# Kernel optimization log

Hardware: AMD Instinct MI355X
Metric: run time of the kernel (lower is better)

The kernel has to match this reference:

```python
import jax, jax.numpy as jnp
from jax import lax

D_MODEL = 2048
BATCH = 1
SEQ = 8192
DEPTH = 2

GRID_W = 64
CTX_LEN = 256
HEAD_DIM = 128
N_HEADS = D_MODEL // HEAD_DIM
NA_HEADS = N_HEADS // 2
NA_WIN_H = 8
NA_WIN_W = 16
SW_HEADS = N_HEADS - NA_HEADS
SW_KV_HEADS = 2
SW_RADIUS = 128
GQA_HEADS = N_HEADS
GQA_KV_HEADS = 4
BLOCK = 128
D_FF = ((8 * D_MODEL // 3 + 255) // 256) * 256
MACARON_WEIGHT = 0.5
ROPE_THETA = 10000.0
EPS = 1e-6
NEG_INF = -1e30
N_MOD = 9
N_EVEN = (DEPTH + 1) // 2
N_ODD = DEPTH // 2
AB_IN = (NA_HEADS + SW_HEADS + 2 * NA_HEADS + 2 * SW_KV_HEADS) * HEAD_DIM
C_IN = (GQA_HEADS + 2 * GQA_KV_HEADS) * HEAD_DIM
ATTN_SCALE = HEAD_DIM ** -0.5


def rms_norm(x, g):
    xf = x.astype(jnp.float32)
    y = xf * lax.rsqrt(jnp.mean(xf * xf, axis=-1, keepdims=True) + EPS)
    return (y * g.astype(jnp.float32)).astype(x.dtype)


def modulate(x, g, shift, scale):
    return rms_norm(x, g) * (1 + scale) + shift


def heads(t, n):
    return t.reshape(t.shape[:-1] + (n, HEAD_DIM))


def swiglu(h, w_gate, w_up, w_down):
    return (jax.nn.silu(h @ w_gate) * (h @ w_up)) @ w_down


def axial_rope_tables(n_tokens):
    t = jnp.arange(n_tokens)
    row = (t // GRID_W).astype(jnp.float32)
    col = (t % GRID_W).astype(jnp.float32)
    axis_dim = HEAD_DIM // 2
    inv = ROPE_THETA ** (-jnp.arange(0, axis_dim, 2, dtype=jnp.float32) / axis_dim)
    ang = jnp.concatenate([row[:, None] * inv, col[:, None] * inv], axis=-1)
    return jnp.cos(ang), jnp.sin(ang)


def apply_rope(x, cos, sin):
    x1, x2 = jnp.split(x.astype(jnp.float32), 2, axis=-1)
    c = cos[None, :, None, :]
    s = sin[None, :, None, :]
    return jnp.concatenate([x1 * c - x2 * s, x1 * s + x2 * c], axis=-1).astype(x.dtype)


def ctx_self_attention(q, k, v, sink=None):
    B, L, Hq, d = q.shape
    Hk = k.shape[2]
    G = Hq // Hk
    qg = q.reshape(B, L, Hk, G, d)
    s = jnp.einsum('blkgd,bmkd->bkglm', qg, k).astype(jnp.float32) * ATTN_SCALE
    if sink is not None:
        sk = jnp.broadcast_to(sink.reshape(Hk, G)[None, :, :, None, None].astype(jnp.float32), s.shape[:-1] + (1,))
        s = jnp.concatenate([s, sk], axis=-1)
    p = jax.nn.softmax(s, axis=-1)[..., :L].astype(v.dtype)
    o = jnp.einsum('bkglm,bmkd->blkgd', p, v)
    return o.reshape(B, L, Hq * d)


def neighbourhood_attention(q, k, v, kc, vc, rel_bias):
    B, S, H, d = q.shape
    rows = S // GRID_W
    wh = min(NA_WIN_H, rows)
    ww = NA_WIN_W
    n_win = wh * ww
    col = jnp.arange(GRID_W)
    cs = jnp.clip(col - ww // 2, 0, GRID_W - ww)
    col_idx = cs[:, None] + jnp.arange(ww)[None, :]
    dc = col_idx - col[:, None]

    def row_block(r):
        rs = jnp.clip(r - wh // 2, 0, rows - wh)
        row_idx = rs + jnp.arange(wh)
        dr = row_idx - r
        tok = (row_idx[None, :, None] * GRID_W + col_idx[:, None, :]).reshape(GRID_W, n_win)
        kw = jnp.take(k, tok, axis=1)
        vw = jnp.take(v, tok, axis=1)
        qr = lax.dynamic_slice_in_dim(q, r * GRID_W, GRID_W, axis=1)
        bias = rel_bias[:, dr[None, :, None] + NA_WIN_H - 1, dc[:, None, :] + NA_WIN_W - 1]
        bias = bias.reshape(H, GRID_W, n_win).astype(jnp.float32)
        s_win = jnp.einsum('bqhd,bqnhd->bhqn', qr, kw).astype(jnp.float32) * ATTN_SCALE + bias[None]
        s_ctx = jnp.einsum('bqhd,bmhd->bhqm', qr, kc).astype(jnp.float32) * ATTN_SCALE
        p = jax.nn.softmax(jnp.concatenate([s_win, s_ctx], axis=-1), axis=-1).astype(v.dtype)
        return (jnp.einsum('bhqn,bqnhd->bqhd', p[..., :n_win], vw)
                + jnp.einsum('bhqm,bmhd->bqhd', p[..., n_win:], vc))

    out = lax.map(row_block, jnp.arange(rows))
    return out.transpose(1, 0, 2, 3, 4).reshape(B, S, H * d)


def sliding_window_attention(q, k, v, kc, vc, sink):
    B, S, Hq, d = q.shape
    Hk = k.shape[2]
    G = Hq // Hk
    L = kc.shape[1]
    nb = S // BLOCK
    pad = ((0, 0), (BLOCK, BLOCK), (0, 0), (0, 0))

    def bands(t):
        tp = jnp.pad(t, pad).reshape(B, nb + 2, BLOCK, Hk, d)
        return jnp.concatenate([tp[:, :-2], tp[:, 1:-1], tp[:, 2:]], axis=2)

    kb = bands(k)
    vb = bands(v)
    qb = q.reshape(B, nb, BLOCK, Hk, G, d)
    s_win = jnp.einsum('bnikgd,bnjkd->bnkgij', qb, kb).astype(jnp.float32) * ATTN_SCALE
    i = jnp.arange(BLOCK)[:, None]
    j = jnp.arange(3 * BLOCK)[None, :]
    rel = j - BLOCK - i
    kpos = jnp.arange(nb)[:, None] * BLOCK - BLOCK + jnp.arange(3 * BLOCK)[None, :]
    valid = (jnp.abs(rel) <= SW_RADIUS)[None] & ((kpos >= 0) & (kpos < S))[:, None, :]
    s_win = jnp.where(valid[None, :, None, None], s_win, NEG_INF)
    s_ctx = jnp.einsum('bnikgd,bmkd->bnkgim', qb, kc).astype(jnp.float32) * ATTN_SCALE
    s_sink = jnp.broadcast_to(sink.reshape(Hk, G)[None, None, :, :, None, None].astype(jnp.float32),
                              s_win.shape[:-1] + (1,))
    p = jax.nn.softmax(jnp.concatenate([s_win, s_ctx, s_sink], axis=-1), axis=-1).astype(v.dtype)
    nw = 3 * BLOCK
    o = (jnp.einsum('bnkgij,bnjkd->bnikgd', p[..., :nw], vb)
         + jnp.einsum('bnkgim,bmkd->bnikgd', p[..., nw:nw + L], vc))
    return o.reshape(B, S, Hq * d)


def dense_block_attention(q, k, v, kc, vc):
    B, S, Hq, d = q.shape
    Hk = k.shape[2]
    G = Hq // Hk
    nb = S // BLOCK
    kk = jnp.concatenate([k, kc], axis=1)
    vv = jnp.concatenate([v, vc], axis=1)
    qb = q.reshape(B, nb, BLOCK, Hk, G, d).transpose(1, 0, 2, 3, 4, 5)

    def blk(qi):
        s = jnp.einsum('bikgd,bjkd->bkgij', qi, kk).astype(jnp.float32) * ATTN_SCALE
        p = jax.nn.softmax(s, axis=-1).astype(vv.dtype)
        return jnp.einsum('bkgij,bjkd->bikgd', p, vv)

    o = lax.map(blk, qb)
    return o.transpose(1, 0, 2, 3, 4, 5).reshape(B, S, Hq * d)


def mixer_na_sw(h, hc, w_in, w_out, na_qg, na_kg, rel_bias, sw_qg, sw_kg, sink, cos, sin, with_ctx):
    qa_d = NA_HEADS * HEAD_DIM
    q_d = qa_d + SW_HEADS * HEAD_DIM
    kva = NA_HEADS * HEAD_DIM
    kvb = SW_KV_HEADS * HEAD_DIM

    def q_split(p):
        qa = rms_norm(heads(p[..., :qa_d], NA_HEADS), na_qg)
        qb = rms_norm(heads(p[..., qa_d:], SW_HEADS), sw_qg)
        return qa, qb

    def kv_split(p):
        ka = rms_norm(heads(p[..., :kva], NA_HEADS), na_kg)
        va = heads(p[..., kva:2 * kva], NA_HEADS)
        kb = rms_norm(heads(p[..., 2 * kva:2 * kva + kvb], SW_KV_HEADS), sw_kg)
        vb = heads(p[..., 2 * kva + kvb:], SW_KV_HEADS)
        return ka, va, kb, vb

    p = h @ w_in
    qa, qb = q_split(p[..., :q_d])
    ka, va, kb, vb = kv_split(p[..., q_d:])
    qb = apply_rope(qb, cos, sin)
    kb = apply_rope(kb, cos, sin)
    ka_c, va_c, kb_c, vb_c = kv_split(hc @ w_in[:, q_d:])
    o_a = neighbourhood_attention(qa, ka, va, ka_c, va_c, rel_bias)
    o_b = sliding_window_attention(qb, kb, vb, kb_c, vb_c, sink)
    out = jnp.concatenate([o_a, o_b], axis=-1) @ w_out
    out_c = None
    if with_ctx:
        qa_c, qb_c = q_split(hc @ w_in[:, :q_d])
        out_c = jnp.concatenate([ctx_self_attention(qa_c, ka_c, va_c),
                                 ctx_self_attention(qb_c, kb_c, vb_c, sink)], axis=-1) @ w_out
    return out, out_c


def mixer_gqa(h, hc, w_in, w_out, q_gain, k_gain, cos, sin, with_ctx):
    qd = GQA_HEADS * HEAD_DIM
    kd = GQA_KV_HEADS * HEAD_DIM
    p = h @ w_in
    q = apply_rope(rms_norm(heads(p[..., :qd], GQA_HEADS), q_gain), cos, sin)
    k = apply_rope(rms_norm(heads(p[..., qd:qd + kd], GQA_KV_HEADS), k_gain), cos, sin)
    v = heads(p[..., qd + kd:], GQA_KV_HEADS)
    pc = hc @ w_in[:, qd:]
    kc = rms_norm(heads(pc[..., :kd], GQA_KV_HEADS), k_gain)
    vc = heads(pc[..., kd:], GQA_KV_HEADS)
    out = dense_block_attention(q, k, v, kc, vc) @ w_out
    out_c = None
    if with_ctx:
        qc = rms_norm(heads(hc @ w_in[:, :qd], GQA_HEADS), q_gain)
        out_c = ctx_self_attention(qc, kc, vc) @ w_out
    return out, out_c


def setup_inputs(seed: int = 0) -> dict:
    key = jax.random.key(seed)
    ks = jax.random.split(key, 24)
    f32 = jnp.float32
    nrm = lambda k, shape, s: jax.random.normal(k, shape, f32) * s
    gain = lambda k, shape: 1.0 + 0.02 * jax.random.normal(k, shape, f32)
    return {
        'x': nrm(ks[0], (BATCH, SEQ, D_MODEL), 1.0),
        'c': nrm(ks[1], (BATCH, D_MODEL), 1.0),
        'ctx': nrm(ks[2], (BATCH, CTX_LEN, D_MODEL), 1.0),
        'c_ctx': nrm(ks[3], (D_MODEL,), 1.0),
        'adaln_w': nrm(ks[4], (DEPTH, D_MODEL, N_MOD * D_MODEL), 0.5 * D_MODEL ** -0.5),
        'adaln_b': nrm(ks[5], (DEPTH, N_MOD * D_MODEL), 0.02),
        'norm_g': gain(ks[6], (DEPTH, 3, D_MODEL)),
        'ffn_w_gate': nrm(ks[7], (DEPTH, 2, D_MODEL, D_FF), D_MODEL ** -0.5),
        'ffn_w_up': nrm(ks[8], (DEPTH, 2, D_MODEL, D_FF), D_MODEL ** -0.5),
        'ffn_w_down': nrm(ks[9], (DEPTH, 2, D_FF, D_MODEL), D_FF ** -0.5),
        'ab_w_in': nrm(ks[10], (N_EVEN, D_MODEL, AB_IN), D_MODEL ** -0.5),
        'ab_w_out': nrm(ks[11], (N_EVEN, N_HEADS * HEAD_DIM, D_MODEL), (N_HEADS * HEAD_DIM) ** -0.5),
        'na_q_gain': gain(ks[12], (N_EVEN, HEAD_DIM)),
        'na_k_gain': gain(ks[13], (N_EVEN, HEAD_DIM)),
        'na_rel_bias': nrm(ks[14], (N_EVEN, NA_HEADS, 2 * NA_WIN_H - 1, 2 * NA_WIN_W - 1), 0.1),
        'sw_q_gain': gain(ks[15], (N_EVEN, HEAD_DIM)),
        'sw_k_gain': gain(ks[16], (N_EVEN, HEAD_DIM)),
        'sw_sink': nrm(ks[17], (N_EVEN, SW_HEADS), 0.5),
        'gqa_w_in': nrm(ks[18], (N_ODD, D_MODEL, C_IN), D_MODEL ** -0.5),
        'gqa_w_out': nrm(ks[19], (N_ODD, GQA_HEADS * HEAD_DIM, D_MODEL), (GQA_HEADS * HEAD_DIM) ** -0.5),
        'gqa_q_gain': gain(ks[20], (N_ODD, HEAD_DIM)),
        'gqa_k_gain': gain(ks[21], (N_ODD, HEAD_DIM)),
    }


def reference(x, c, ctx, c_ctx, adaln_w, adaln_b, norm_g, ffn_w_gate, ffn_w_up, ffn_w_down,
              ab_w_in, ab_w_out, na_q_gain, na_k_gain, na_rel_bias, sw_q_gain, sw_k_gain, sw_sink,
              gqa_w_in, gqa_w_out, gqa_q_gain, gqa_k_gain):
    S = x.shape[1]
    cos, sin = axial_rope_tables(S)
    xc = ctx
    for i in range(DEPTH):
        with_ctx = i < DEPTH - 1
        m = [t[:, None, :] for t in jnp.split(jax.nn.silu(c) @ adaln_w[i] + adaln_b[i], N_MOD, axis=-1)]
        mc = jnp.split(jax.nn.silu(c_ctx) @ adaln_w[i] + adaln_b[i], N_MOD, axis=-1)
        wa = (ffn_w_gate[i, 0], ffn_w_up[i, 0], ffn_w_down[i, 0])
        x = x + MACARON_WEIGHT * m[2] * swiglu(modulate(x, norm_g[i, 0], m[0], m[1]), *wa)
        xc = xc + MACARON_WEIGHT * mc[2] * swiglu(modulate(xc, norm_g[i, 0], mc[0], mc[1]), *wa)
# ... rest of the reference not shown
```

## Files before the change

### kernel.hip

```cpp
#include <hip/hip_runtime.h>
#include <hip/hip_cooperative_groups.h>
#include <cstdio>
#include <cstdint>
namespace cg = cooperative_groups;

#ifndef MK_MULTI
#define MK_MULTI 0
#endif

constexpr int SEQ = 8192, CTXL = 256, MT = SEQ + CTXL, DM = 2048, FF = 5632, NMODV = 9 * DM;
constexpr int AB_IN = 4608, C_IN = 3072, GRIDW = 64;
constexpr float EPS = 1e-6f;
constexpr int NPHASE = 23;
constexpr int NSPLIT_DOWN = 22, NT_SPLIT_DOWN = 4;
constexpr int NSPLIT_OUT = 16, NT_SPLIT_OUT = 2;

constexpr size_t MiB = 1u << 20;
constexpr size_t WS_MOD = 0;
constexpr size_t WS_XC = 1 * MiB;
constexpr size_t WS_PART = 4 * MiB;
constexpr size_t WS_H = 52 * MiB;
constexpr size_t WS_O = 88 * MiB;
constexpr size_t WS_P = 124 * MiB;
constexpr size_t WS_A = 200 * MiB;
constexpr size_t WS_WGU = 292 * MiB;
constexpr size_t WS_WD = 468 * MiB;
constexpr size_t WS_WABIN = 556 * MiB;
constexpr size_t WS_WABOUT = 574 * MiB;
constexpr size_t WS_WGIN = 582 * MiB;
constexpr size_t WS_WGOUT = 594 * MiB;
constexpr size_t WS_END = 602 * MiB;
constexpr size_t WGU_ELEMS = (size_t)2 * FF * DM, WD_ELEMS = (size_t)DM * FF;

constexpr int LDS_BYTES = 143360;

typedef unsigned short bf16_t;
typedef short bf16x8 __attribute__((ext_vector_type(8)));
typedef short s16x4 __attribute__((ext_vector_type(4)));
typedef float f32x4 __attribute__((ext_vector_type(4)));
typedef float f32x2 __attribute__((ext_vector_type(2)));
typedef float f32x16 __attribute__((ext_vector_type(16)));
typedef unsigned u32x4 __attribute__((ext_vector_type(4)));
typedef unsigned u32x2 __attribute__((ext_vector_type(2)));
#define LAS __attribute__((address_space(3)))

__device__ __forceinline__ unsigned cvt_pk_bf16(float lo, float hi) { unsigned r; asm volatile("v_cvt_pk_bf16_f32 %0, %1, %2" : "=v"(r) : "v"(lo), "v"(hi)); return r; }
__device__ __forceinline__ int TID() { int t = threadIdx.x; asm volatile("" : "+v"(t)); return t; }
__device__ __forceinline__ int BID() { int b = blockIdx.x; asm volatile("" : "+s"(b)); return b; }
__device__ __forceinline__ float bf2f(unsigned short b) { return __uint_as_float(((unsigned)b) << 16); }
__device__ __forceinline__ float wave_sum(float v) {
#pragma unroll
    for (int o = 1; o < 64; o <<= 1) v += __shfl_xor(v, o);
    return v;
}

namespace pg8 {
constexpr int BM = 256, BK = 64, HALF = 128, HTB = HALF * BK * 2, STAGE_BYTES = 8 * HTB, NXCD = 8, WGM = 8;
__host__ __device__ __forceinline__ int lds_byte(int r, int c) { const int st = (r >> 4) * 2 + (c >> 5), rr = r & 15, cc = c & 31, ob = rr * 64 + cc * 2; return st * 1024 + (ob ^ (((ob >> 9) & 1) << 5)); }
__host__ __device__ __forceinline__ void stage_rc(int b, int& R, int& C) { const int st = b / 1024, sb = b % 1024, swz = sb ^ (((sb >> 9) & 1) << 5); R = (st >> 1) * 16 + swz / 64; C = (st & 1) * 32 + (swz % 64) / 2; }
__host__ __device__ __forceinline__ int perm32(int rho) { const int n = rho >> 4, i = rho & 15; return 8 * (i >> 2) + 4 * n + (i & 3); }

struct Unit { int pm, pn, k0, nt, split; };
struct Gemm { const bf16_t* A; const bf16_t* Bt; int K; };

struct Sched {
    int nM, nN, nwg, G, c, nt_full, nsplit_units, split_nt, split_pm;
    __device__ __forceinline__ void init(int nM_, int nN_, int K, int G_, int c_, int nsplit, int snt, int spm) {
        nM = nM_; nN = nN_; nwg = nM * nN; G = G_; c = c_; nt_full = K / BK; nsplit_units = nsplit * nN_; split_nt = snt; split_pm = spm; }
    __device__ __forceinline__ bool next(int i, Unit& u) const {
        const long L = (long)i * G + c;
        const bool reg = L < nwg; const int s = reg ? 0 : (int)(L - nwg);
        if (!reg && s >= nsplit_units) return false;
        int wgid = reg ? (int)L : 0; { const int q = nwg / NXCD, r = nwg % NXCD, xcd = wgid % NXCD, off = wgid / NXCD; wgid = (xcd < r ? xcd * (q + 1) : r * (q + 1) + (xcd - r) * q) + off; }
        const int nig = WGM * nN, gid = wgid / nig, fm = gid * WGM, gsz = (nM - fm) < WGM ? (nM - fm) : WGM;
        const int pm_r = fm + ((wgid % nig) % gsz), pn_r = (wgid % nig) / gsz;
        const int pn_s = s % nN, sp_s = s / nN;
        u.pm = __builtin_amdgcn_readfirstlane(reg ? pm_r : split_pm); u.pn = __builtin_amdgcn_readfirstlane(reg ? pn_r : pn_s);
        u.split = __builtin_amdgcn_readfirstlane(reg ? -1 : sp_s); u.k0 = __builtin_amdgcn_readfirstlane(reg ? 0 : sp_s * split_nt); u.nt = __builtin_amdgcn_readfirstlane(reg ? nt_full : split_nt);
        return true;
    }
};

struct EpiBf16 {
    static constexpr bool PERM = true;
    bf16_t* O; int ldc;
    __device__ __forceinline__ void operator()(const f32x4 (&acc)[2][2][4][2], const Unit& u, int wr, int wc, int fr, int fq) const {
        asm volatile("" : "+v"(fr), "+v"(fq));
        const int row0 = u.pm * BM + wr * 64 + fr; const int col0 = u.pn * BM + wc * 32 + 8 * fq;
#pragma unroll
        for (int ai = 0; ai < 2; ++ai)
#pragma unroll
            for (int m = 0; m < 4; ++m) { bf16_t* rowp = O + (size_t)(row0 + ai * HALF + m * 16) * ldc + col0;
#pragma unroll
                for (int bj = 0; bj < 2; ++bj) { const f32x4 v0 = acc[ai][bj][m][0], v1 = acc[ai][bj][m][1];
                    u32x4 w; w.x = cvt_pk_bf16(v0[0], v0[1]); w.y = cvt_pk_bf16(v0[2], v0[3]); w.z = cvt_pk_bf16(v1[0], v1[1]); w.w = cvt_pk_bf16(v1[2], v1[3]);
                    *(u32x4*)(rowp + bj * HALF) = w; } }
    }
};
__device__ __forceinline__ float silu_mul(float g, float u) { const float e = __builtin_amdgcn_exp2f(-g * 1.4426950408889634f); return g * __builtin_amdgcn_rcpf(1.0f + e) * u; }
struct EpiSwiGLU {
    static constexpr bool PERM = true;
    bf16_t* O; int ldc;
    __device__ __forceinline__ void operator()(const f32x4 (&acc)[2][2][4][2], const Unit& u, int wr, int wc, int fr, int fq) const {
        asm volatile("" : "+v"(fr), "+v"(fq));
        const int row0 = u.pm * BM + wr * 64 + fr; const int col0 = u.pn * HALF + wc * 32 + 8 * fq;
#pragma unroll
        for (int ai = 0; ai < 2; ++ai)
#pragma unroll
            for (int m = 0; m < 4; ++m) { bf16_t* rowp = O + (size_t)(row0 + ai * HALF + m * 16) * ldc + col0;
                const f32x4 g0 = acc[ai][0][m][0], g1 = acc[ai][0][m][1], u0 = acc[ai][1][m][0], u1 = acc[ai][1][m][1];
                u32x4 w; w.x = cvt_pk_bf16(silu_mul(g0[0], u0[0]), silu_mul(g0[1], u0[1])); w.y = cvt_pk_bf16(silu_mul(g0[2], u0[2]), silu_mul(g0[3], u0[3]));
                w.z = cvt_pk_bf16(silu_mul(g1[0], u1[0]), silu_mul(g1[1], u1[1])); w.w = cvt_pk_bf16(silu_mul(g1[2], u1[2]), silu_mul(g1[3], u1[3]));
                *(u32x4*)rowp = w; }
    }
};
struct EpiResid {
    static constexpr bool PERM = false;
    float* X; const float* gate; float coef; float* part;
    __device__ __forceinline__ void operator()(const f32x4 (&acc)[2][2][4][2], const Unit& u, int wr, int wc, int fr, int fq) const {
        asm volatile("" : "+v"(fr), "+v"(fq));
        const int col0 = u.pn * BM + wc * 32 + 4 * fq;
        if (u.split < 0) {
            f32x4 gv[2][2];
#pragma unroll
            for (int bj = 0; bj < 2; ++bj)
#pragma unroll
                for (int n = 0; n < 2; ++n) gv[bj][n] = *(const f32x4*)(gate + col0 + bj * HALF + n * 16) * coef;
#pragma unroll
            for (int ai = 0; ai < 2; ++ai)
#pragma unroll
                for (int m = 0; m < 4; ++m) { float* rowp = X + (size_t)(u.pm * BM + ai * HALF + wr * 64 + m * 16 + fr) * DM + col0;
#pragma unroll
                    for (int bj = 0; bj < 2; ++bj)
#pragma unroll
                        for (int n = 0; n < 2; ++n) { f32x4* p = (f32x4*)(rowp + bj * HALF + n * 16); *p = *p + gv[bj][n] * acc[ai][bj][m][n]; }
                    asm volatile("" ::: "memory"); }
        } else {
            float* base = part + (size_t)u.split * 256 * DM;
#pragma unroll
            for (int ai = 0; ai < 2; ++ai)
#pragma unroll
                for (int m = 0; m < 4; ++m) { float* rowp = base + (size_t)(ai * HALF + wr * 64 + m * 16 + fr) * DM + col0;
#pragma unroll
                    for (int bj = 0; bj < 2; ++bj)
#pragma unroll
                        for (int n = 0; n < 2; ++n) *(f32x4*)(rowp + bj * HALF + n * 16) = acc[ai][bj][m][n]; }
        }
    }
};

template <class Epi, bool ALIGN_EPI, bool SP2>
__device__ __forceinline__ void gemm_phase(LAS unsigned char* lds, const Gemm g, const Sched& S, const Epi& E) {
    const int tid = TID(), wid = __builtin_amdgcn_readfirstlane(tid >> 6), lane = tid & 63, wr = wid >> 2, wc = wid & 3, fr = lane & 15, fq = lane >> 4;
    const int K = g.K;
    unsigned voffA[2], voffB[2];
#pragma unroll
    for (int i = 0; i < 2; ++i) { int R, C; stage_rc(tid * 16 + i * 8192, R, C); const int Rb = Epi::PERM ? ((R & ~31) + perm32(R & 31)) : R;
        voffA[i] = (unsigned)(R * K + C) * 2u; voffB[i] = (unsigned)(Rb * K + C) * 2u; }
    const size_t kstep = (size_t)(BK * 2);
    const size_t hstep = (size_t)HALF * K * 2;
    const size_t tstep = 2 * hstep;
    const unsigned ldsw = (unsigned)wid * 1024u;
    const int aoff = lds_byte(wr * 64 + fr, fq * 8), boff = lds_byte(wc * 32 + fr, fq * 8);
#define PG8_SA(b, h) (((b) * 2 + (h)) * HTB)
#define PG8_SB(b, h) ((4 + (b) * 2 + (h)) * HTB)
#define PG8_STAGE(bufoff, gbase, voff) do { _Pragma("unroll") for (int _i = 0; _i < 2; ++_i) \
        __builtin_amdgcn_global_load_lds((const unsigned*)((const char*)(gbase) + (voff)[_i]), (LAS unsigned*)(lds + (bufoff) + ldsw + _i * 8192), 16, 0, 0); } while (0)
#define PG8_LDA(dst, b, h) do { _Pragma("unroll") for (int m = 0; m < 4; ++m) _Pragma("unroll") for (int k = 0; k < 2; ++k) dst[m][k] = *(const LAS bf16x8*)(lds + PG8_SA(b, h) + aoff + m * 2048 + k * 1024); } while (0)
#define PG8_LDB(dst, b, h) do { _Pragma("unroll") for (int n = 0; n < 2; ++n) _Pragma("unroll") for (int k = 0; k < 2; ++k) dst[n][k] = *(const LAS bf16x8*)(lds + PG8_SB(b, h) + boff + n * 2048 + k * 1024); } while (0)
#define PG8_MMA(ai, bj, At, Bt) do { __builtin_amdgcn_s_setprio(1); _Pragma("unroll") for (int m = 0; m < 4; ++m) _Pragma("unroll") for (int n = 0; n < 2; ++n) _Pragma("unroll") for (int k = 0; k < 2; ++k) \
        acc[ai][bj][m][n] = __builtin_amdgcn_mfma_f32_16x16x32_bf16(Bt[n][k], At[m][k], acc[ai][bj][m][n], 0, 0, 0); __builtin_amdgcn_s_setprio(0); } while (0)
#define PG8_WAIT_V(n) asm volatile("s_waitcnt vmcnt(" #n ")" ::: "memory")
#define PG8_WAIT_L(n) asm volatile("s_waitcnt lgkmcnt(" #n ")" ::: "memory")
#define PG8_BAR __builtin_amdgcn_s_barrier()
#define PG8_SCHED __builtin_amdgcn_sched_barrier(0)
    Unit cur, nxt; int ui = 0;
    if (!S.next(0, cur)) return;
    f32x4 acc[2][2][4][2];
#pragma unroll
    for (int a = 0; a < 2; ++a)
#pragma unroll
        for (int b = 0; b < 2; ++b)
#pragma unroll
            for (int m = 0; m < 4; ++m)
#pragma unroll
                for (int n = 0; n < 2; ++n) acc[a][b][m][n] = (f32x4){0.f, 0.f, 0.f, 0.f};
    bf16x8 At[4][2], B0[2][2], B1[2][2];
// ... 319 lines not shown
            mod[(size_t)(layer * 2 + v) * NMODV + col0 + j] = s; }
        __syncthreads();
    }
    LAS float* scr = (LAS float*)((LAS unsigned char*)lds_g + wave * 16384);
    const int gw = bid * 8 + wave, NGW = G * 8;
    constexpr int I_GU1 = (DM / 64) * (FF / 32);
    constexpr int I_D1 = (FF / 64) * (DM / 32);
    constexpr int I_GU = 8 * I_GU1, I_D = 4 * I_D1, I_ABI = (DM / 64) * (AB_IN / 32), I_SQ = (DM / 64) * (DM / 32), I_GI = (DM / 64) * (C_IN / 32);
    constexpr int NITEMS = I_GU + I_D + I_ABI + I_SQ + I_GI + I_SQ;
    bf16_t* wgu = (bf16_t*)(a.ws + WS_WGU); bf16_t* wd = (bf16_t*)(a.ws + WS_WD);
    for (int it = gw; it < NITEMS; it += NGW) {
        int r = it;
        if (r < I_GU) { const int q = r / I_GU1, lf = q >> 1, gu = q & 1; r -= q * I_GU1;
            transpose_item((gu ? a.in[I_WU] : a.in[I_WG]) + (size_t)lf * DM * FF, DM, FF, wgu + (size_t)lf * WGU_ELEMS, 1 + gu, scr, r, lane); continue; }
        r -= I_GU;
        if (r < I_D) { const int lf = r / I_D1; r -= lf * I_D1; transpose_item(a.in[I_WD] + (size_t)lf * FF * DM, FF, DM, wd + (size_t)lf * WD_ELEMS, 0, scr, r, lane); continue; }
        r -= I_D;
        if (r < I_ABI) { transpose_item(a.in[I_ABIN], DM, AB_IN, (bf16_t*)(a.ws + WS_WABIN), 0, scr, r, lane); continue; }
        r -= I_ABI;
        if (r < I_SQ) { transpose_item(a.in[I_ABOUT], DM, DM, (bf16_t*)(a.ws + WS_WABOUT), 0, scr, r, lane); continue; }
        r -= I_SQ;
        if (r < I_GI) { transpose_item(a.in[I_GIN], DM, C_IN, (bf16_t*)(a.ws + WS_WGIN), 0, scr, r, lane); continue; }
        r -= I_GI;
        transpose_item(a.in[I_GOUT], DM, DM, (bf16_t*)(a.ws + WS_WGOUT), 0, scr, r, lane);
    }
}

__device__ __forceinline__ void modulate_phase(const float* xsrc, float* xcopy, const float* csrc, float* cdst, const float* part, int nsplit, const float* cgate, float ccoef,
                                               const float* g, const float* shift_l, const float* scale_l, const float* shift_c, const float* scale_c, bf16_t* h, int nrows, int G) {
    const int tid = TID(), lane = tid & 63, wave = tid >> 6;
    const int gw = BID() * 8 + wave, NGW = G * 8;
    for (int row = gw; row < nrows; row += NGW) {
        const bool isctx = row >= SEQ;
        f32x4 v[8];
        if (!isctx) {
            const f32x4* xr = (const f32x4*)(xsrc + (size_t)row * DM) + lane;
#pragma unroll
            for (int j = 0; j < 8; ++j) v[j] = xr[64 * j];
            if (xcopy) { f32x4* xo = (f32x4*)(xcopy + (size_t)row * DM) + lane;
#pragma unroll
                for (int j = 0; j < 8; ++j) xo[64 * j] = v[j]; }
        } else {
            const int r = row - SEQ;
            const f32x4* xr = (const f32x4*)(csrc + (size_t)r * DM) + lane;
#pragma unroll
            for (int j = 0; j < 8; ++j) v[j] = xr[64 * j];
            if (nsplit > 0) {
                f32x4 s[8];
#pragma unroll
                for (int j = 0; j < 8; ++j) s[j] = (f32x4){0.f, 0.f, 0.f, 0.f};
                for (int sp = 0; sp < nsplit; ++sp) { const f32x4* pr = (const f32x4*)(part + ((size_t)sp * 256 + r) * DM) + lane;
#pragma unroll
                    for (int j = 0; j < 8; ++j) s[j] += pr[64 * j]; }
#pragma unroll
                for (int j = 0; j < 8; ++j) { const f32x4 gt = *((const f32x4*)cgate + lane + 64 * j); v[j] += ccoef * gt * s[j]; }
            }
            if (cdst) { f32x4* xo = (f32x4*)(cdst + (size_t)r * DM) + lane;
#pragma unroll
                for (int j = 0; j < 8; ++j) xo[64 * j] = v[j]; }
        }
        float ss = 0.f;
#pragma unroll
        for (int j = 0; j < 8; ++j) ss += (v[j].x * v[j].x + v[j].y * v[j].y) + (v[j].z * v[j].z + v[j].w * v[j].w);
        const float rstd = 1.0f / sqrtf(wave_sum(ss) * (1.0f / DM) + EPS);
        const f32x4* sh = (const f32x4*)(isctx ? shift_c : shift_l) + lane; const f32x4* scl = (const f32x4*)(isctx ? scale_c : scale_l) + lane;
        const f32x4* gg = (const f32x4*)g + lane;
        u32x2* ho = (u32x2*)(h + (size_t)row * DM) + lane;
#pragma unroll
        for (int j = 0; j < 8; ++j) { const f32x4 y = (v[j] * rstd) * gg[64 * j]; const f32x4 z = y * (scl[64 * j] + 1.0f) + sh[64 * j];
            u32x2 w; w.x = cvt_pk_bf16(z.x, z.y); w.y = cvt_pk_bf16(z.z, z.w); ho[64 * j] = w; }
    }
}

__device__ __forceinline__ void qknorm_phase(const Args& a, int layer, int G) {
    const int tid = TID(), lane = tid & 63, wave = tid >> 6, hw = lane >> 5, l5 = lane & 31;
    const int gw = BID() * 8 + wave, NGW = G * 8;
    bf16_t* P = (bf16_t*)(a.ws + WS_P); const int ld = layer == 0 ? AB_IN : C_IN;
    const int npairs = layer == 0 ? 13 : 10;
    const int d0 = 2 * l5, d1 = d0 + 1;
    const float inv0 = exp2f(-(float)(d0 & 31) * (13.287712379549449f / 32.0f)), inv1 = exp2f(-(float)(d1 & 31) * (13.287712379549449f / 32.0f));
    for (int row = gw; row < MT; row += NGW) {
        const bool isctx = row >= SEQ;
        const float pos = (l5 < 16) ? (float)(row >> 6) : (float)(row & 63);
        float c0 = 1.f, s0 = 0.f, c1 = 1.f, s1 = 0.f;
        if (!isctx) { float rv0 = pos * inv0 * 0.15915494309189535f, rv1 = pos * inv1 * 0.15915494309189535f; rv0 -= floorf(rv0); rv1 -= floorf(rv1);
            s0 = __builtin_amdgcn_sinf(rv0); c0 = __builtin_amdgcn_cosf(rv0); s1 = __builtin_amdgcn_sinf(rv1); c1 = __builtin_amdgcn_cosf(rv1); }
        bf16_t* prow = P + (size_t)row * ld;
        for (int it = 0; it < npairs; ++it) {
            int slot = 2 * it + hw; const float* gain; bool rope;
            if (layer == 0) { if (slot >= 24) slot += 8;
                if (slot < 8) { gain = a.in[I_NAQG]; rope = false; } else if (slot < 16) { gain = a.in[I_SWQG]; rope = true; }
                else if (slot < 24) { gain = a.in[I_NAKG]; rope = false; } else { gain = a.in[I_SWKG]; rope = true; } }
            else { if (slot < 16) gain = a.in[I_GQG]; else gain = a.in[I_GKG]; rope = true; }
            unsigned* p1 = (unsigned*)(prow + slot * 128 + d0); unsigned* p2 = (unsigned*)(prow + slot * 128 + 64 + d0);
            const unsigned w1 = *p1, w2 = *p2;
            float x10 = __uint_as_float(w1 << 16), x11 = __uint_as_float(w1 & 0xffff0000u), x20 = __uint_as_float(w2 << 16), x21 = __uint_as_float(w2 & 0xffff0000u);
            float ss = x10 * x10 + x11 * x11 + x20 * x20 + x21 * x21;
#pragma unroll
            for (int o = 1; o < 32; o <<= 1) ss += __shfl_xor(ss, o);
            const float rstd = 1.0f / sqrtf(ss * (1.0f / 128.0f) + EPS);
            x10 = x10 * rstd * gain[d0]; x11 = x11 * rstd * gain[d1]; x20 = x20 * rstd * gain[64 + d0]; x21 = x21 * rstd * gain[64 + d1];
            float y10 = x10, y11 = x11, y20 = x20, y21 = x21;
            if (rope && !isctx) { y10 = x10 * c0 - x20 * s0; y20 = x10 * s0 + x20 * c0; y11 = x11 * c1 - x21 * s1; y21 = x11 * s1 + x21 * c1; }
            *p1 = cvt_pk_bf16(y10, y11); *p2 = cvt_pk_bf16(y20, y21);
        }
    }
}

__device__ __forceinline__ void attn_phase0(const Args& a, unsigned char* lds_g, int G) {
    bf16_t* P = (bf16_t*)(a.ws + WS_P); bf16_t* O = (bf16_t*)(a.ws + WS_O);
    float* biasL = (float*)(lds_g + att::BIAS_OFF);
    const int tid0 = TID();
    for (int un = BID(); un < 528; un += G) {
        att::UnitP u; u.ldq = AB_IN; u.ldk = AB_IN; u.ldo = DM; u.sink_l2e = -INFINITY;
        if (un < 256) {
            const int h = un & 7, qb = un >> 3;
            for (int i = tid0; i < 465; i += 512) biasL[i] = a.in[I_NABIAS][h * 465 + i] * att::INV_SCALE;
            __syncthreads();
            u.Q = P + (size_t)(256 * qb) * AB_IN + h * 128; u.K = P + (16 + h) * 128; u.V = P + (24 + h) * 128; u.O = O + (size_t)(256 * qb) * DM + h * 128;
            u.NT = 16; u.base_row = 0; u.qb = qb;
            att::attn_unit<att::NA, 1>(u, (char*)lds_g);
        } else if (un < 512) {
            const int hq = (un - 256) & 7, qb = (un - 256) >> 3, kvh = hq >> 2;
            u.Q = P + (size_t)(256 * qb) * AB_IN + (8 + hq) * 128; u.K = P + (32 + kvh) * 128; u.V = P + (34 + kvh) * 128; u.O = O + (size_t)(256 * qb) * DM + (8 + hq) * 128;
            u.NT = 12; u.base_row = 0; u.qb = qb; u.sink_l2e = a.in[I_SINK][hq] * 1.4426950408889634f;
            att::attn_unit<att::SW, 1>(u, (char*)lds_g);
        } else {
            const int hh = un - 512;
            u.Q = P + (size_t)SEQ * AB_IN + hh * 128; u.O = O + (size_t)SEQ * DM + hh * 128;
            const bool nah = hh < 8; const int hq = nah ? 0 : hh - 8, kvh = hq >> 2;
            const int kslot = nah ? 16 + hh : 32 + kvh, vslot = nah ? 24 + hh : 34 + kvh;
            u.K = P + kslot * 128; u.V = P + vslot * 128;
            const float sk = a.in[I_SINK][hq] * 1.4426950408889634f; u.sink_l2e = nah ? -INFINITY : sk;
            u.NT = 4; u.base_row = SEQ; u.qb = 0;
            att::attn_unit<att::DENSE, 2>(u, (char*)lds_g);
        }
    }
}
__device__ __forceinline__ void attn_phase1(const Args& a, unsigned char* lds_g, int G) {
    bf16_t* P = (bf16_t*)(a.ws + WS_P); bf16_t* O = (bf16_t*)(a.ws + WS_O);
    const int bid = BID();
    for (int i = 0;; ++i) {
        int un;
        if ((G & 7) == 0) { const int x = bid & 7, j = (bid >> 3) + i * (G >> 3); if (j >= 64) break; un = x * 64 + j; }
        else { un = bid + i * G; if (un >= 512) break; }
        const int h = un >> 5, qb = un & 31, kvh = h >> 2;
        att::UnitP u; u.ldq = C_IN; u.ldk = C_IN; u.ldo = DM; u.sink_l2e = -INFINITY;
        u.Q = P + (size_t)(256 * qb) * C_IN + h * 128; u.K = P + (16 + kvh) * 128; u.V = P + (20 + kvh) * 128; u.O = O + (size_t)(256 * qb) * DM + h * 128;
        u.NT = MT / 64; u.base_row = 0; u.qb = qb;
        att::attn_unit<att::DENSE, 2>(u, (char*)lds_g);
    }
}

__global__ void __launch_bounds__(512, 2) mk_fwd(Args a) {
    extern __shared__ __attribute__((aligned(16))) unsigned char lds[];
    cg::grid_group grid = cg::this_grid();
    const int G = gridDim.x;
    LAS unsigned char* lds3 = (LAS unsigned char*)lds;
    float* mod = (float*)(a.ws + WS_MOD);
    float* xc = (float*)(a.ws + WS_XC); float* part = (float*)(a.ws + WS_PART);
    bf16_t* H = (bf16_t*)(a.ws + WS_H); bf16_t* O = (bf16_t*)(a.ws + WS_O); bf16_t* P = (bf16_t*)(a.ws + WS_P); bf16_t* A = (bf16_t*)(a.ws + WS_A);
    for (int ph = a.ph_lo; ph < a.ph_hi; ++ph) {
        if (ph == 0) { phase0(a, lds, G); }
        else {
            const int layer = (ph - 1) / 11, sub = (ph - 1) % 11;
            const float* mL = mod + (size_t)(layer * 2 + 0) * NMODV; const float* mC = mod + (size_t)(layer * 2 + 1) * NMODV;
            const bool with_ctx = layer == 0;
            if (sub == 0 || sub == 3 || sub == 8) {
                const int k = sub == 0 ? 0 : (sub == 3 ? 1 : 2);
                const bool first = (ph == 1);
                const float* xsrc = first ? a.in[I_X] : a.out; float* xcopy = first ? a.out : nullptr;
                const float* csrc = first ? a.in[I_CTX] : xc;
                const bool upd_prev = (sub == 0 && layer == 1);
                const int nsplit = (upd_prev || sub == 3) ? NSPLIT_DOWN : ((sub == 8) ? NSPLIT_OUT : 0);
                const float* cgate = upd_prev ? (mod + (size_t)(0 * 2 + 1) * NMODV + 8 * DM) : (sub == 3 ? mC + 2 * DM : mC + 5 * DM);
                const float ccoef = (sub == 8) ? 1.0f : 0.5f;
                const int nrows = (sub == 8 && !with_ctx) ? SEQ : MT;
                modulate_phase(xsrc, xcopy, csrc, xc, part, nsplit, cgate, ccoef, a.in[I_NORMG] + (size_t)(layer * 3 + k) * DM,
                               mL + (3 * k) * DM, mL + (3 * k + 1) * DM, mC + (3 * k) * DM, mC + (3 * k + 1) * DM, H, nrows, G);
            } else if (sub == 1 || sub == 9) {
                const int f = sub == 1 ? 0 : 1; const int nM = (f == 1 && !with_ctx) ? SEQ / 256 : MT / 256;
                pg8::Gemm g{H, (const bf16_t*)(a.ws + WS_WGU) + (size_t)(layer * 2 + f) * WGU_ELEMS, DM};
                pg8::Sched S; S.init(nM, 2 * FF / 256, DM, G, BID(), 0, 0, 0);
                pg8::EpiSwiGLU E{A, FF};
                pg8::gemm_phase<pg8::EpiSwiGLU, true, true>(lds3, g, S, E);
            } else if (sub == 2 || sub == 10) {
                const int f = sub == 2 ? 0 : 1; const bool ctxrows = !(f == 1 && !with_ctx);
                pg8::Gemm g{A, (const bf16_t*)(a.ws + WS_WD) + (size_t)(layer * 2 + f) * WD_ELEMS, FF};
                pg8::Sched S; S.init(SEQ / 256, DM / 256, FF, G, BID(), ctxrows ? NSPLIT_DOWN : 0, NT_SPLIT_DOWN, SEQ / 256);
                pg8::EpiResid E{a.out, mL + (f == 0 ? 2 : 8) * DM, 0.5f, part};
                pg8::gemm_phase<pg8::EpiResid, true, true>(lds3, g, S, E);
            } else if (sub == 4) {
                const int N = layer == 0 ? AB_IN : C_IN;
                pg8::Gemm g{H, (const bf16_t*)(a.ws + (layer == 0 ? WS_WABIN : WS_WGIN)), DM};
                pg8::Sched S; S.init(MT / 256, N / 256, DM, G, BID(), 0, 0, 0);
                pg8::EpiBf16 E{P, N};
                pg8::gemm_phase<pg8::EpiBf16, true, true>(lds3, g, S, E);
            } else if (sub == 5) { qknorm_phase(a, layer, G); }
            else if (sub == 6) { if (layer == 0) attn_phase0(a, lds, G); else attn_phase1(a, lds, G); }
            else if (sub == 7) {
                pg8::Gemm g{O, (const bf16_t*)(a.ws + (layer == 0 ? WS_WABOUT : WS_WGOUT)), DM};
                pg8::Sched S; S.init(SEQ / 256, DM / 256, DM, G, BID(), with_ctx ? NSPLIT_OUT : 0, NT_SPLIT_OUT, SEQ / 256);
                pg8::EpiResid E{a.out, mL + 5 * DM, 1.0f, part};
                pg8::gemm_phase<pg8::EpiResid, true, true>(lds3, g, S, E);
            }
        }
        if (ph + 1 < a.ph_hi) grid.sync();
    }
}

extern "C" void kernel_launch(void* const* d_in, const int* in_sizes, int n_in, void* d_out, int out_size, void* d_ws, size_t ws_size, hipStream_t stream) {
    static int grid = 0;
    if (grid == 0) {
        if (n_in != 22 || out_size != SEQ * DM || ws_size < WS_END) { fprintf(stderr, "kernel_launch: unexpected shapes (n_in %d out %d ws %zu)\n", n_in, out_size, ws_size); grid = -1; return; }
        int dev = 0, cus = 0, per_cu = 0;
        hipGetDevice(&dev); hipDeviceGetAttribute(&cus, hipDeviceAttributeMultiprocessorCount, dev);
        if (hipFuncSetAttribute((const void*)mk_fwd, hipFuncAttributeMaxDynamicSharedMemorySize, LDS_BYTES) != hipSuccess) { fprintf(stderr, "kernel_launch: hipFuncSetAttribute failed\n"); grid = -1; return; }
        if (hipOccupancyMaxActiveBlocksPerMultiprocessor(&per_cu, (const void*)mk_fwd, 512, LDS_BYTES) != hipSuccess || per_cu < 1) { fprintf(stderr, "kernel_launch: occupancy query gave %d\n", per_cu); per_cu = 1; }
        (void)hipGetLastError();
        grid = cus * per_cu;
        if (grid > 256) grid = 256;
    }
    if (grid < 0) return;
    Args a{};
    for (int i = 0; i < 22; ++i) a.in[i] = (const float*)d_in[i];
    a.out = (float*)d_out; a.ws = (unsigned char*)d_ws;
#if MK_MULTI
    for (int p = 0; p < NPHASE; ++p) { a.ph_lo = p; a.ph_hi = p + 1; hipLaunchKernelGGL(mk_fwd, dim3(grid), dim3(512), LDS_BYTES, stream, a); }
#else
    a.ph_lo = 0; a.ph_hi = NPHASE;
    void* args[] = {&a};
    hipError_t e = hipLaunchCooperativeKernel((const void*)mk_fwd, dim3(grid), dim3(512), args, LDS_BYTES, stream);
    if (e != hipSuccess) fprintf(stderr, "cooperative launch failed: %s (grid %d)\n", hipGetErrorString(e), grid);
#endif
}
```

Baseline: 4.312 ms.

## Replace cooperative grid.sync with hierarchical per-XCD atomic barrier

Every grid.sync after the first is replaced by a two-level barrier. Blocks first count arrivals on a per-XCD counter identified from the hardware XCC id. The last arriver on each XCD then bumps a top-level counter and releases its XCD through a generation word. The aim is to cut the cost of the 22 full-grid syncs by reducing contention on a single global atomic. It adds a memset of the barrier area per launch, spin loops with timeout caps, and REPMASK-gated repeat paths that serve as timing probes and are off by default.

```diff
diff --git a/kernel.hip b/kernel.hip
--- a/kernel.hip
+++ b/kernel.hip
@@ -4,6 +4,9 @@
 #include <cstdint>
 namespace cg = cooperative_groups;
 
+#ifndef REPMASK
+#define REPMASK 0
+#endif
 #ifndef MK_MULTI
 #define MK_MULTI 0
 #endif
@@ -17,6 +20,7 @@
 
 constexpr size_t MiB = 1u << 20;
 constexpr size_t WS_MOD = 0;
+constexpr size_t WS_BAR = 512 * 1024, BAR_BYTES = 16384;
 constexpr size_t WS_XC = 1 * MiB;
 constexpr size_t WS_PART = 4 * MiB;
 constexpr size_t WS_H = 52 * MiB;
@@ -33,6 +37,7 @@
 constexpr size_t WGU_ELEMS = (size_t)2 * FF * DM, WD_ELEMS = (size_t)DM * FF;
 
 constexpr int LDS_BYTES = 143360;
+constexpr int MISC_OFF = 135168;
 
 typedef unsigned short bf16_t;
 typedef short bf16x8 __attribute__((ext_vector_type(8)));
@@ -658,16 +663,81 @@
     }
 }
 
+#define XB_TMO      128
+#define XB_XCNT(j)  (256  + 64 * (j))
+#define XB_XSUB(j)  (1280 + 64 * (j))
+#define XB_XGEN(j)  (2304 + 64 * (j))
+#define XB_TOP      3328
+#define XB_TOPGEN   3392
+#define XCD_BAR_WORDS 3456
+#define XB_SPIN_CAP (1u << 18)
+__device__ __forceinline__ unsigned xb_ld(unsigned* p)              { return __hip_atomic_load(p, __ATOMIC_RELAXED, __HIP_MEMORY_SCOPE_AGENT); }
+__device__ __forceinline__ unsigned xb_add(unsigned* p, unsigned v) { return __hip_atomic_fetch_add(p, v, __ATOMIC_RELAXED, __HIP_MEMORY_SCOPE_AGENT); }
+__device__ __forceinline__ unsigned xb_xcc_id() { return (unsigned)__builtin_amdgcn_s_getreg((3 << 11) | 20) & 0xFu; }
+#define XB_SPIN(cond, bar) do { unsigned _sp = 0; while (cond) { __builtin_amdgcn_s_sleep(1); \
+    if ((++_sp & 255u) == 0u) { if (xb_ld(&(bar)[XB_TMO])) break; if (_sp > XB_SPIN_CAP) { atomicAdd(&(bar)[XB_TMO], 1u); break; } } } } while (0)
+struct XcdBarrier { unsigned* bar; unsigned x; volatile LAS unsigned* st; };
+__device__ __forceinline__ XcdBarrier xcd_barrier_post(unsigned* bar, volatile LAS unsigned* st) {
+    XcdBarrier b; b.bar = bar; b.x = xb_xcc_id(); b.st = st;
+    if (threadIdx.x == 0) (void)xb_add(&bar[XB_XCNT(b.x)], 1u);
+    return b;
+}
+__device__ __forceinline__ void xcd_barrier_complete(unsigned* bar, unsigned x, unsigned& nloc, unsigned& nx) {
+    const unsigned G = gridDim.x * gridDim.y * gridDim.z;
+    unsigned sum, cnt, mine, sp = 0u;
+    for (;;) {
+        sum = 0u; cnt = 0u; mine = 0u;
+#pragma unroll
+        for (unsigned j = 0; j < 16; ++j) { const unsigned c = xb_ld(&bar[XB_XCNT(j)]); sum += c; cnt += (c > 0u) ? 1u : 0u; mine = (j == x) ? c : mine; }
+        if (sum == G) break;
+        __builtin_amdgcn_s_sleep(1);
+        if ((++sp & 255u) == 0u) { if (xb_ld(&bar[XB_TMO])) break; if (sp > XB_SPIN_CAP) { atomicAdd(&bar[XB_TMO], 1u); break; } }
+    }
+    nloc = mine > 0u ? mine : 1u; nx = cnt > 0u ? cnt : 1u;
+}
+__device__ __forceinline__ void xcd_barrier(const XcdBarrier& b) {
+    asm volatile("s_waitcnt vmcnt(0)" ::: "memory");
+    __syncthreads();
+    if (threadIdx.x == 0) {
+        unsigned* bar = b.bar;
+        __builtin_amdgcn_s_waitcnt(0);
+        unsigned nloc = b.st[0], nx = b.st[1];
+        if (nloc == 0u) { xcd_barrier_complete(bar, b.x, nloc, nx); b.st[0] = nloc; b.st[1] = nx; }
+        const unsigned old = xb_add(&bar[XB_XSUB(b.x)], 1u);
+        const unsigned gen = old / nloc;
+        if (old + 1u == (gen + 1u) * nloc) {
+            __builtin_amdgcn_fence(__ATOMIC_RELEASE, "agent");
+            asm volatile("s_waitcnt vmcnt(0)" ::: "memory");
+            const unsigned og = xb_add(&bar[XB_TOP], 1u);
+            const unsigned tg = og / nx;
+            if (og + 1u == (tg + 1u) * nx) xb_add(&bar[XB_TOPGEN], 1u);
+            else XB_SPIN(xb_ld(&bar[XB_TOPGEN]) == tg, bar);
+            __builtin_amdgcn_fence(__ATOMIC_ACQUIRE, "agent");
+            xb_add(&bar[XB_XGEN(b.x)], 1u);
+            asm volatile("s_waitcnt vmcnt(0)" ::: "memory");
+        } else {
+            XB_SPIN(xb_ld(&bar[XB_XGEN(b.x)]) == gen, bar);
+            __builtin_amdgcn_fence(__ATOMIC_ACQUIRE, "agent");
+            asm volatile("s_waitcnt vmcnt(0)" ::: "memory");
+        }
+    }
+    __syncthreads();
+}
+
 __global__ void __launch_bounds__(512, 2) mk_fwd(Args a) {
     extern __shared__ __attribute__((aligned(16))) unsigned char lds[];
     cg::grid_group grid = cg::this_grid();
     const int G = gridDim.x;
     LAS unsigned char* lds3 = (LAS unsigned char*)lds;
+    volatile LAS unsigned* misc = (volatile LAS unsigned*)(lds3 + MISC_OFF);
+    if (threadIdx.x < 2) misc[threadIdx.x] = 0u;
+    __syncthreads();
+    XcdBarrier bar = xcd_barrier_post((unsigned*)(a.ws + WS_BAR), misc);
     float* mod = (float*)(a.ws + WS_MOD);
     float* xc = (float*)(a.ws + WS_XC); float* part = (float*)(a.ws + WS_PART);
     bf16_t* H = (bf16_t*)(a.ws + WS_H); bf16_t* O = (bf16_t*)(a.ws + WS_O); bf16_t* P = (bf16_t*)(a.ws + WS_P); bf16_t* A = (bf16_t*)(a.ws + WS_A);
     for (int ph = a.ph_lo; ph < a.ph_hi; ++ph) {
-        if (ph == 0) { phase0(a, lds, G); }
+        if (ph == 0) { phase0(a, lds, G); if (REPMASK & 1) { __syncthreads(); phase0(a, lds, G); } }
         else {
             const int layer = (ph - 1) / 11, sub = (ph - 1) % 11;
             const float* mL = mod + (size_t)(layer * 2 + 0) * NMODV; const float* mC = mod + (size_t)(layer * 2 + 1) * NMODV;
@@ -690,6 +760,7 @@
                 pg8::Sched S; S.init(nM, 2 * FF / 256, DM, G, BID(), 0, 0, 0);
                 pg8::EpiSwiGLU E{A, FF};
                 pg8::gemm_phase<pg8::EpiSwiGLU, true, true>(lds3, g, S, E);
+                if (REPMASK & 2) pg8::gemm_phase<pg8::EpiSwiGLU, true, true>(lds3, g, S, E);
             } else if (sub == 2 || sub == 10) {
                 const int f = sub == 2 ? 0 : 1; const bool ctxrows = !(f == 1 && !with_ctx);
                 pg8::Gemm g{A, (const bf16_t*)(a.ws + WS_WD) + (size_t)(layer * 2 + f) * WD_ELEMS, FF};
@@ -702,8 +773,9 @@
                 pg8::Sched S; S.init(MT / 256, N / 256, DM, G, BID(), 0, 0, 0);
                 pg8::EpiBf16 E{P, N};
                 pg8::gemm_phase<pg8::EpiBf16, true, true>(lds3, g, S, E);
+                if (REPMASK & 16) pg8::gemm_phase<pg8::EpiBf16, true, true>(lds3, g, S, E);
             } else if (sub == 5) { qknorm_phase(a, layer, G); }
-            else if (sub == 6) { if (layer == 0) attn_phase0(a, lds, G); else attn_phase1(a, lds, G); }
+            else if (sub == 6) { if (layer == 0) { attn_phase0(a, lds, G); if (REPMASK & 32) attn_phase0(a, lds, G); } else { attn_phase1(a, lds, G); if (REPMASK & 4) attn_phase1(a, lds, G); } }
             else if (sub == 7) {
                 pg8::Gemm g{O, (const bf16_t*)(a.ws + (layer == 0 ? WS_WABOUT : WS_WGOUT)), DM};
                 pg8::Sched S; S.init(SEQ / 256, DM / 256, DM, G, BID(), with_ctx ? NSPLIT_OUT : 0, NT_SPLIT_OUT, SEQ / 256);
@@ -711,7 +783,9 @@
                 pg8::gemm_phase<pg8::EpiResid, true, true>(lds3, g, S, E);
             }
         }
-        if (ph + 1 < a.ph_hi) grid.sync();
+        if (ph + 1 < a.ph_hi) {
+            if (ph == a.ph_lo) grid.sync(); else xcd_barrier(bar);
+            if (REPMASK & 8) xcd_barrier(bar); }
     }
 }
 
@@ -728,6 +802,7 @@
         if (grid > 256) grid = 256;
     }
     if (grid < 0) return;
+    if (hipMemsetAsync((char*)d_ws + WS_BAR, 0, BAR_BYTES, stream) != hipSuccess) { fprintf(stderr, "kernel_launch: memset failed\n"); return; }
     Args a{};
     for (int i = 0; i < 22; ++i) a.in[i] = (const float*)d_in[i];
     a.out = (float*)d_out; a.ws = (unsigned char*)d_ws;
```

After: 3.938 ms. 8.7% less time.
